# Kernel optimization log

Measured on AMD Instinct MI355X. Metric: run time of the kernel, lower is better.

Reference implementation:

```python
"""Hybrid chunk-causal streaming-encoder trunk: DEPTH layers of
[adaLN-modulated RMSNorm -> three parallel token mixers (forgetting attention,
multi-head latent attention, stick-breaking attention) -> per-branch projection
to D_MODEL -> per-channel sigmoid-gated merge -> output projection -> gated residual]
followed by [adaLN-modulated RMSNorm -> SwiGLU FFN -> gated residual], then a final RMSNorm.

Inputs:  x (BATCH, SEQ, D_MODEL) float32, c (BATCH, D_MODEL) float32,
         positions (BATCH, SEQ) int32 absolute frame indices, plus per-layer weights.
Output:  (BATCH, SEQ, D_MODEL).
"""
import jax, jax.numpy as jnp
from jax import lax
import numpy as np

D_MODEL = 1024
BATCH = 8
SEQ = 4096
DEPTH = 2

CHUNK = 64
Q_BLOCK = 128
EPS = 1e-6
HEAD_DIM = 64
FOX_HEADS = 8
FOX_W = FOX_HEADS * HEAD_DIM
SB_HEADS = 8
SB_W = SB_HEADS * HEAD_DIM
MLA_HEADS = 8
MLA_Q_RANK = 384
MLA_KV_RANK = 256
MLA_NOPE = 64
MLA_ROPE = 32
MLA_V = 64
MLA_W = MLA_HEADS * MLA_V
ROPE_BASE = 10000.0
N_BRANCH = 3
D_FF = -(-8 * D_MODEL // (3 * 256)) * 256

SPLIT_WIDTHS = (3 * FOX_W, FOX_HEADS, MLA_Q_RANK, MLA_KV_RANK, MLA_ROPE, 3 * SB_W, N_BRANCH * D_MODEL)
IN_WIDTH = int(sum(SPLIT_WIDTHS))
SPLIT_POINTS = [int(p) for p in np.cumsum(SPLIT_WIDTHS)[:-1]]


def rms_norm(x, g):
    xf = x.astype(jnp.float32)
    y = xf * lax.rsqrt(jnp.mean(xf * xf, axis=-1, keepdims=True) + EPS)
    return (y * g.astype(jnp.float32)).astype(x.dtype)


def rope_tables(positions, dim):
    half = dim // 2
    inv = ROPE_BASE ** (-jnp.arange(half, dtype=jnp.float32) / half)
    ang = positions.astype(jnp.float32)[..., None] * inv
    return jnp.cos(ang), jnp.sin(ang)


def apply_rope(x, cos, sin):
    x1, x2 = jnp.split(x.astype(jnp.float32), 2, axis=-1)
    out = jnp.concatenate([x1 * cos - x2 * sin, x1 * sin + x2 * cos], axis=-1)
    return out.astype(x.dtype)


def to_heads(t, n_heads):
    b, s, w = t.shape
    return t.reshape(b, s, n_heads, w // n_heads).transpose(0, 2, 1, 3)


def merge_heads(t):
    b, h, s, d = t.shape
    return t.transpose(0, 2, 1, 3).reshape(b, s, h * d)


def to_blocks(t):
    b, h, s = t.shape[:3]
    t = t.reshape((b, h, s // Q_BLOCK, Q_BLOCK) + t.shape[3:])
    return jnp.moveaxis(t, 2, 0)


def from_blocks(t):
    nb, b, h, qb = t.shape[:4]
    return jnp.moveaxis(t, 0, 2).reshape((b, h, nb * qb) + t.shape[4:])


def fox_attention(q, k, v, log_f):
    s = q.shape[2]
    scale = q.shape[-1] ** -0.5
    cum = jnp.cumsum(log_f, axis=-1)
    kpos = jnp.arange(s)
    starts = jnp.arange(s // Q_BLOCK) * Q_BLOCK

    def block(args):
        qb, fq, start = args
        qpos = start + jnp.arange(Q_BLOCK)
        logits = jnp.einsum('bhqd,bhkd->bhqk', qb, k, preferred_element_type=jnp.float32) * scale
        logits = logits + fq[..., None] - cum[..., None, :]
        logits = jnp.where(kpos[None, :] <= qpos[:, None], logits, -jnp.inf)
        p = jax.nn.softmax(logits, axis=-1)
        return jnp.einsum('bhqk,bhkd->bhqd', p.astype(v.dtype), v)

    return from_blocks(lax.map(block, (to_blocks(q), to_blocks(cum), starts)))


def mla_attention(q_nope, q_rope, k_nope, k_rope, v):
    s = q_nope.shape[2]
    scale = (MLA_NOPE + MLA_ROPE) ** -0.5
    kchunk = jnp.arange(s) // CHUNK
    starts = jnp.arange(s // Q_BLOCK) * Q_BLOCK

    def block(args):
        qn, qr, start = args
        qchunk = (start + jnp.arange(Q_BLOCK)) // CHUNK
        logits = (jnp.einsum('bhqn,bhkn->bhqk', qn, k_nope, preferred_element_type=jnp.float32)
                  + jnp.einsum('bhqr,bkr->bhqk', qr, k_rope, preferred_element_type=jnp.float32)) * scale
        logits = jnp.where(kchunk[None, :] <= qchunk[:, None], logits, -jnp.inf)
        p = jax.nn.softmax(logits, axis=-1)
        return jnp.einsum('bhqk,bhkv->bhqv', p.astype(v.dtype), v)

    return from_blocks(lax.map(block, (to_blocks(q_nope), to_blocks(q_rope), starts)))


def stick_breaking_attention(q, k, v):
    s = q.shape[2]
    scale = q.shape[-1] ** -0.5
    kpos = jnp.arange(s)
    starts = jnp.arange(s // Q_BLOCK) * Q_BLOCK

    def block(args):
        qb, start = args
        qpos = start + jnp.arange(Q_BLOCK)
        mask = kpos[None, :] < qpos[:, None]
        z = jnp.einsum('bhqd,bhkd->bhqk', qb, k, preferred_element_type=jnp.float32) * scale
        log_beta = jax.nn.log_sigmoid(z)
        log_keep = jnp.where(mask, jax.nn.log_sigmoid(-z), 0.0)
        suffix = lax.cumsum(log_keep, axis=3, reverse=True) - log_keep
        a = jnp.where(mask, jnp.exp(log_beta + suffix), 0.0)
        return jnp.einsum('bhqk,bhkd->bhqd', a.astype(v.dtype), v)

    return from_blocks(lax.map(block, (to_blocks(q), starts)))


def setup_inputs(seed: int = 0) -> dict:
    key = jax.random.key(seed)
    ks = jax.random.split(key, 24)

    def nrm(k, shape, fan_in, gain=1.0):
        return jax.random.normal(k, shape, jnp.float32) * (gain * fan_in ** -0.5)

    def gain(k, shape):
        return 1.0 + 0.1 * jax.random.normal(k, shape, jnp.float32)

    x = jax.random.normal(ks[0], (BATCH, SEQ, D_MODEL), jnp.float32)
    c = jax.random.normal(ks[1], (BATCH, D_MODEL), jnp.float32)
    offs = jax.random.randint(ks[2], (BATCH, 1), 0, 10000, dtype=jnp.int32)
    positions = jnp.arange(SEQ, dtype=jnp.int32)[None, :] + offs
    return {
        "x": x,
        "c": c,
        "positions": positions,
        "g_mix": gain(ks[3], (DEPTH, D_MODEL)),
        "w_ada": nrm(ks[4], (DEPTH, D_MODEL, 6 * D_MODEL), D_MODEL, 0.5),
        "b_ada": 0.01 * jax.random.normal(ks[5], (DEPTH, 6 * D_MODEL), jnp.float32),
        "w_in": nrm(ks[6], (DEPTH, D_MODEL, IN_WIDTH), D_MODEL),
        "b_fox_f": jax.random.uniform(ks[7], (DEPTH, FOX_HEADS), jnp.float32, 1.0, 5.0),
        "g_mla_q": gain(ks[8], (DEPTH, MLA_Q_RANK)),
        "w_mla_uq": nrm(ks[9], (DEPTH, MLA_Q_RANK, MLA_HEADS * (MLA_NOPE + MLA_ROPE)), MLA_Q_RANK),
        "g_mla_kv": gain(ks[10], (DEPTH, MLA_KV_RANK)),
        "w_mla_ukv": nrm(ks[11], (DEPTH, MLA_KV_RANK, MLA_HEADS * (MLA_NOPE + MLA_V)), MLA_KV_RANK),
        "w_o_fox": nrm(ks[12], (DEPTH, FOX_W, D_MODEL), FOX_W),
        "w_o_mla": nrm(ks[13], (DEPTH, MLA_W, D_MODEL), MLA_W),
        "w_o_sb": nrm(ks[14], (DEPTH, SB_W, D_MODEL), SB_W),
        "w_out": nrm(ks[15], (DEPTH, D_MODEL, D_MODEL), D_MODEL),
        "g_ffn": gain(ks[16], (DEPTH, D_MODEL)),
        "w_ffn_gate": nrm(ks[17], (DEPTH, D_MODEL, D_FF), D_MODEL),
        "w_ffn_up": nrm(ks[18], (DEPTH, D_MODEL, D_FF), D_MODEL),
        "w_ffn_down": nrm(ks[19], (DEPTH, D_FF, D_MODEL), D_FF),
        "g_final": gain(ks[20], (D_MODEL,)),
    }


def reference(x, c, positions, g_mix, w_ada, b_ada, w_in, b_fox_f, g_mla_q, w_mla_uq, g_mla_kv,
              w_mla_ukv, w_o_fox, w_o_mla, w_o_sb, w_out, g_ffn, w_ffn_gate, w_ffn_up, w_ffn_down,
              g_final):
    b, s, d = x.shape
    cos, sin = rope_tables(positions, MLA_ROPE)
    cond = jax.nn.silu(c)
    for l in range(DEPTH):
        mod = (cond @ w_ada[l] + b_ada[l]).reshape(b, 6, d)
        sh_a, sc_a, gt_a, sh_f, sc_f, gt_f = [mod[:, i, None, :] for i in range(6)]

        u = rms_norm(x, g_mix[l]) * (1 + sc_a) + sh_a
        proj = u @ w_in[l]
        fox_qkv, fox_f, mla_ql, mla_kvl, mla_kr, sb_qkv, gate_logit = jnp.split(proj, SPLIT_POINTS, axis=-1)

        fq, fk, fv = [to_heads(t, FOX_HEADS) for t in jnp.split(fox_qkv, 3, axis=-1)]
        log_f = jax.nn.log_sigmoid((fox_f + b_fox_f[l]).astype(jnp.float32)).transpose(0, 2, 1)
        y_fox = merge_heads(fox_attention(fq, fk, fv, log_f))

        cq = rms_norm(mla_ql, g_mla_q[l])
        q = to_heads(cq @ w_mla_uq[l], MLA_HEADS)
        q_nope = q[..., :MLA_NOPE]
        q_rope = apply_rope(q[..., MLA_NOPE:], cos[:, None], sin[:, None])
        ckv = rms_norm(mla_kvl, g_mla_kv[l])
        kv = to_heads(ckv @ w_mla_ukv[l], MLA_HEADS)
        k_nope, mla_v = kv[..., :MLA_NOPE], kv[..., MLA_NOPE:]
        k_rope = apply_rope(mla_kr, cos, sin)
        y_mla = merge_heads(mla_attention(q_nope, q_rope, k_nope, k_rope, mla_v))

        sq, sk, sv = [to_heads(t, SB_HEADS) for t in jnp.split(sb_qkv, 3, axis=-1)]
        y_sb = merge_heads(stick_breaking_attention(sq, sk, sv))

        g = jax.nn.sigmoid(gate_logit.astype(jnp.float32)).astype(x.dtype).reshape(b, s, N_BRANCH, d)
        merged = (g[:, :, 0] * (y_fox @ w_o_fox[l])
                  + g[:, :, 1] * (y_mla @ w_o_mla[l])
                  + g[:, :, 2] * (y_sb @ w_o_sb[l]))
        x = x + gt_a * (merged @ w_out[l])

        u = rms_norm(x, g_ffn[l]) * (1 + sc_f) + sh_f
        h = jax.nn.silu(u @ w_ffn_gate[l]) * (u @ w_ffn_up[l])
        x = x + gt_f * (h @ w_ffn_down[l])
    return rms_norm(x, g_final)
```

## Files before the change

kernel.hip:

```cpp
#include <hip/hip_runtime.h>
#include <hip/hip_cooperative_groups.h>
#include <cstdint>
#include <cstdio>
namespace cg = cooperative_groups;

#ifndef MEGA
#define MEGA 1
#endif

typedef unsigned short bf16_t;
typedef short bf16x8 __attribute__((ext_vector_type(8)));
typedef float f32x16 __attribute__((ext_vector_type(16)));
typedef float f32x4 __attribute__((ext_vector_type(4)));
typedef unsigned u32x2 __attribute__((ext_vector_type(2)));
#define DI __device__ __forceinline__
typedef unsigned u32x4 __attribute__((ext_vector_type(4)));
#define GLOAD16(dst, ptr) asm volatile("global_load_dwordx4 %0, %1, off" : "=v"(dst) : "v"(ptr))
#define GLOAD4(dst, ptr)  asm volatile("global_load_dword %0, %1, off" : "=v"(dst) : "v"(ptr))
#define MFMA(a, b, c) __builtin_amdgcn_mfma_f32_32x32x16_bf16((a), (b), (c), 0, 0, 0)

namespace pg8 {
#define PG8_LAS __attribute__((address_space(3)))
typedef unsigned short bf16_t;
typedef short bf16x8 __attribute__((ext_vector_type(8)));
// ... 135 lines not shown
#undef PG8_MMA
#undef PG8_WAIT_V
#undef PG8_WAIT_L
#undef PG8_BAR
#undef PG8_SCHED
}
}

constexpr int T_TOK = 32768;
constexpr int SEQ = 4096;
constexpr float LOG2E = 1.4426950408889634f;
constexpr float FOX_QS = 0.125f * 1.4426950408889634f;
constexpr float MLA_QS = 0.10206207261596575f * 1.4426950408889634f;
constexpr float EPS = 1e-6f;

constexpr size_t W_IN = 0, W_GATE = 4063232, W_UQ = 7208960, W_UKV = 7503872, W_OF = 7766016, W_OM = 8290304, W_OS = 8814592,
                 W_OUT = 9338880, W_FGU = 10387456, W_FD = 16154624, W_LAYER = 19038208;

constexpr int SMEM_BYTES = 2 * 74752 + 64 + 16;

struct Params {
    const float* x; const float* c; const int* pos;
    const float* g_mix; const float* w_ada; const float* b_ada; const float* w_in; const float* b_fox_f;
    const float* g_mla_q; const float* w_mla_uq; const float* g_mla_kv; const float* w_mla_ukv;
    const float* w_o_fox; const float* w_o_mla; const float* w_o_sb; const float* w_out;
    const float* g_ffn; const float* w_ffn_gate; const float* w_ffn_up; const float* w_ffn_down; const float* g_final;
    float* out;
    bf16_t* wt; float* mod; float* ropetab; float* logf; float* cum;
    bf16_t* u; bf16_t* qf; bf16_t* kf; bf16_t* vtf; bf16_t* qs; bf16_t* ks; bf16_t* vts;
    bf16_t* ql; bf16_t* kvl; bf16_t* kr; bf16_t* qn; bf16_t* qr; bf16_t* kn; bf16_t* vtm;
    bf16_t* merged; bf16_t* h;
    unsigned* bar; float* kmax;
    bf16_t* gs0; bf16_t* gs1; bf16_t* gs2;
};
typedef const __attribute__((address_space(4))) Params* KargPtr;
#if defined(__HIP_DEVICE_COMPILE__)
__device__ __forceinline__ KargPtr karg() { KargPtr pp = (KargPtr)__builtin_amdgcn_kernarg_segment_ptr(); asm volatile("" : "+s"(pp)); return pp; }
#else
__device__ __forceinline__ KargPtr karg() { return nullptr; }
#endif

__device__ double ROPE_POLY[11] = {-1.0 / 6, 1.0 / 120, -1.0 / 5040, 1.0 / 362880, -1.0 / 39916800,
    -0.5, 1.0 / 24, -1.0 / 720, 1.0 / 40320, -1.0 / 3628800, 1.0 / 479001600};
__device__ const float ROPE_INV[16] = {1.0f, 0.5623413324356079f, 0.3162277638912201f, 0.17782793939113617f, 0.10000000149011612f, 0.05623413249850273f,
    0.03162277489900589f, 0.017782794311642647f, 0.009999999776482582f, 0.005623413249850273f, 0.003162277629598975f, 0.0017782794311642647f,
    0.0010000000474974513f, 0.000562341301701963f, 0.0003162277571391314f, 0.00017782794020604342f};

typedef __bf16 bf16x2_t __attribute__((ext_vector_type(2)));
typedef float f32x2_t __attribute__((ext_vector_type(2)));
DI unsigned pack_bf16(float lo, float hi) { const f32x2_t v = {lo, hi}; const bf16x2_t b = __builtin_convertvector(v, bf16x2_t); return __builtin_bit_cast(unsigned, b); }
DI bf16_t f2bf(float x) { return (bf16_t)(pack_bf16(x, 0.f) & 0xffffu); }
DI int vhalf() { return __builtin_amdgcn_readfirstlane((int)(threadIdx.x >> 8)); }
DI int tidx() { int t = threadIdx.x & 255; asm volatile("" : "+v"(t)); return t; }
DI int bidx() { int t = __builtin_amdgcn_readfirstlane((int)(blockIdx.x * 2 + (threadIdx.x >> 8))); asm volatile("" : "+s"(t)); return t; }
DI int gdim() { int t = gridDim.x * 2; asm volatile("" : "+s"(t)); return t; }
constexpr int VSMEM = 74752;
constexpr int FLAGS_OFF = 2 * VSMEM;
DI float fexp2(float x) { return __builtin_amdgcn_exp2f(x); }
DI float flog2(float x) { return __builtin_amdgcn_logf(x); }
DI float frcp(float x) { return __builtin_amdgcn_rcpf(x); }
DI float sigmoidf_(float x) { return frcp(1.0f + fexp2(-x * LOG2E)); }

DI bool next_tile(int it, int MT, int NT, int& mt, int& nt) {
    const int perx = gdim() >> 3, xcd = bidx() & 7, slot = bidx() >> 3;
    const long L = ((long)it * 8 + xcd) * perx + slot;
    if (L >= (long)MT * NT) return false;
// ... 265 lines not shown
#pragma unroll
    for (int qi = 0; qi < 2; ++qi) { const float f = rs[wn * 64 + qi * 32 + r] * sc;
#pragma unroll
        for (int pi = 0; pi < 2; ++pi)
#pragma unroll
            for (int i = 0; i < 16; ++i) acc[pi][qi][i] *= f; }
}
DI void scale_acc_p(f32x16 (&acc)[2][2], const float* rs) {
    const int lane = tidx() & 63, wm = tidx() >> 7, hh = lane >> 5;
#pragma unroll
    for (int pi = 0; pi < 2; ++pi)
#pragma unroll
        for (int g = 0; g < 4; ++g) { const f32x4 f = *(const f32x4*)(rs + wm * 64 + pi * 32 + 8 * g + 4 * hh);
#pragma unroll
            for (int qi = 0; qi < 2; ++qi)
#pragma unroll
                for (int e = 0; e < 4; ++e) acc[pi][qi][4 * g + e] *= f[e]; }
}

DI int map_col(int map, int n) {
    switch (map) {
    case 1:
        if (n < 1024) return n;
        if (n < 2048) return 2216 + (n - 1024);
        if (n < 2432) return 1544 + (n - 2048);
        if (n < 2688) return 1928 + (n - 2432);
        if (n < 2816) { const int c = n - 2688; if (c < 16) return 2184 + c; if (c < 32) return 2200 + (c - 16); if (c < 40) return 1536 + (c - 32); return -1; }
        if (n < 3328) return 1024 + (n - 2816);
        if (n < 3840) return 3240 + (n - 3328);
        return -1;
    case 2: return 3752 + n;
    case 3:
        if (n < 512) return (n >> 6) * 96 + (n & 63);
        { const int cc = n - 512, tt = cc >> 7, c7 = cc & 127, wn = c7 >> 6, ni = (c7 >> 5) & 1, c = c7 & 31; const int head = tt * 4 + wn * 2 + (c >> 4); return head * 96 + 64 + ni * 16 + (c & 15); }
    case 4:
        if (n < 512) return (n >> 6) * 128 + (n & 63);
        { const int n2 = n - 512; return (n2 >> 6) * 128 + 64 + (n2 & 63); }
    case 5: return (n >> 5) * 16 + (n & 15);
    default: return n;
    }
}

DI void transpose_tile(const float* __restrict__ src, const float* __restrict__ src2, int ld, int K, bf16_t* __restrict__ dst, int map, const float* __restrict__ kscale, int n0, int k0, float* tile) {
    const int tid = tidx(), tx = tid & 63, ty = tid >> 6;
    const int sc = map_col(map, n0 + tx);
    if (map == 5 && (((n0 + tx) >> 4) & 1)) src = src2;
    const int scc = sc < 0 ? 0 : sc;
    const float* sp = src + (size_t)(k0 + ty) * ld + scc;
    float vals[16];
#pragma unroll
    for (int j = 0; j < 16; ++j) vals[j] = sp[(size_t)(4 * j) * ld];
    if (kscale) {
#pragma unroll
        for (int j = 0; j < 16; ++j) vals[j] *= kscale[k0 + ty + 4 * j];
    }
#pragma unroll
    for (int j = 0; j < 16; ++j) tile[(ty + 4 * j) * 65 + tx] = sc < 0 ? 0.f : vals[j];
    __syncthreads();
    const int n = tid >> 2, kq = (tid & 3) * 16;
    unsigned wv[8];
#pragma unroll
    for (int j = 0; j < 8; ++j) wv[j] = pack_bf16(tile[(kq + 2 * j) * 65 + n], tile[(kq + 2 * j + 1) * 65 + n]);
    uint4* d = (uint4*)(dst + (size_t)(n0 + n) * K + k0 + kq);
    d[0] = make_uint4(wv[0], wv[1], wv[2], wv[3]);
    d[1] = make_uint4(wv[4], wv[5], wv[6], wv[7]);
    __syncthreads();
}
// ... 220 lines not shown
            for (int n = 0; n < 2; ++n) {
                const int col = u.pn * 256 + bj * 128 + wc * 32 + n * 16 + fq * 4;
                const pg8::f32x4 g4 = *(const pg8::f32x4*)(gt + col);
                pg8::f32x4 xv[2][4];
#pragma unroll
                for (int ai = 0; ai < 2; ++ai)
#pragma unroll
                    for (int m = 0; m < 4; ++m) xv[ai][m] = *(const pg8::f32x4*)(xin + (size_t)(row0 + ai * 128 + m * 16) * 1024 + col);
#pragma unroll
                for (int ai = 0; ai < 2; ++ai)
#pragma unroll
                    for (int m = 0; m < 4; ++m) *(pg8::f32x4*)(xout + (size_t)(row0 + ai * 128 + m * 16) * 1024 + col) = xv[ai][m] + g4 * acc[ai][bj][m][n];
            }
    }
};
template <class Epi, bool NAT = false>
DI void big_gemm(const bf16_t* A, const bf16_t* Bt, int N, int K, const Epi& E, unsigned char* smem) {
    __syncthreads();
    pg8::StaticOrder S; S.init(T_TOK, N, (int)gridDim.x, (int)blockIdx.x);
    pg8::Gemm g; g.A = A; g.Bt = Bt; g.M = T_TOK; g.N = N; g.K = K;
    pg8::gemm_phase<Epi, pg8::StaticOrder, true, true, NAT>((PG8_LAS unsigned char*)smem, g, S, E);
    __syncthreads();
}

DI void phase_inproj(KargPtr p, int l, unsigned char* smem_phys) {
    const bf16_t* W = p->wt + (size_t)l * W_LAYER + W_IN;
    { EpiInprojA E; E.qf = p->qf; E.kf = p->kf; E.qs = p->qs; E.ks = p->ks; E.ql = p->ql; E.kvl = p->kvl; E.kr = p->kr; E.logf = p->logf; E.ropetab = p->ropetab; E.bfox = p->b_fox_f + l * 8;
      big_gemm<EpiInprojA, false>(p->u, W, 2816, 1024, E, smem_phys); }
    { EpiInprojV E; E.vtf = p->vtf; E.vts = p->vts;
      big_gemm<EpiInprojV, true>(p->u, W + (size_t)2816 * 1024, 1024, 1024, E, smem_phys); }
}

DI void phase_mla_up(KargPtr p, int l, unsigned char* smem) {
    const int tid = tidx(), lane = tid & 63, w = tid >> 6, wm = w >> 1, wn = w & 1, r = lane & 31, hh = lane >> 5;
    float* rs = (float*)(smem + 73728);
    const bf16_t* WQ = p->wt + (size_t)l * W_LAYER + W_UQ;
    const bf16_t* WKV = p->wt + (size_t)l * W_LAYER + W_UKV;
    for (int it = 0;; ++it) {
        const int L = it * gdim() + bidx(); if (L >= 3584) break;
        int mt, nt; if (L < 1536) { mt = L / 6; nt = L % 6; } else { mt = (L - 1536) >> 3; nt = 6 + ((L - 1536) & 7); }
        const int m0 = mt * 128, b = m0 >> 12, s0 = m0 & 4095;
        const bool isq = nt < 6;
        const int K = isq ? 384 : 256;
        const bf16_t* A = (isq ? p->ql : p->kvl) + (size_t)m0 * K;
        __syncthreads();
        {
            const int row = tid >> 1, half = tid & 1; const int hk = K >> 1;
            const uint4* ar = (const uint4*)(A + (size_t)row * K + half * hk);
            float ss = 0.f;
#pragma unroll 8
            for (int j = 0; j < (hk >> 3); ++j) {
                const uint4 v = ar[j];
                const unsigned uu[4] = {v.x, v.y, v.z, v.w};
#pragma unroll
                for (int e = 0; e < 4; ++e) { const float lo = __uint_as_float(uu[e] << 16), hi = __uint_as_float(uu[e] & 0xffff0000u); ss += lo * lo + hi * hi; }
            }
            ss += __shfl_xor(ss, 1);
            if (half == 0) rs[row] = rsqrtf(ss / (float)K + EPS);
        }
        __syncthreads();
        f32x16 acc[2][2]; zero_acc(acc);
        if (isq) {
            const bf16_t* Bw = WQ + (size_t)nt * 128 * 384;
            if (nt < 4) {
                gemm_mainloop<64>(Bw, 384, A, 384, 384, acc, smem);
                scale_acc_q(acc, rs, MLA_QS);
                stage_store_128(acc, p->qn + (size_t)m0 * 512 + nt * 128, 512, smem);
            } else {
                gemm_mainloop<64>(A, 384, Bw, 384, 384, acc, smem);
                const int tt = nt - 4; const int head = tt * 4 + wn * 2 + (r >> 4), ii = r & 15;
                const float* __restrict__ rt = p->ropetab; bf16_t* __restrict__ qrp = p->qr;
#pragma unroll
                for (int mi = 0; mi < 2; ++mi) {
                    const int rbase = wm * 64 + mi * 32 + 4 * hh;
                    f32x2_t cs[16];
#pragma unroll
                    for (int i = 0; i < 16; ++i) cs[i] = *(const f32x2_t*)(rt + 2 * ((m0 + rbase + 8 * (i >> 2) + (i & 3)) * 16 + ii));
#pragma unroll
                    for (int i = 0; i < 16; ++i) {
                        const int row = rbase + 8 * (i >> 2) + (i & 3);
                        const int t = m0 + row; const float sc = rs[row] * MLA_QS;
                        const float x1 = acc[mi][0][i] * sc, x2 = acc[mi][1][i] * sc;
                        qrp[t * 256 + head * 32 + ii] = f2bf(x1 * cs[i][0] - x2 * cs[i][1]);
                        qrp[t * 256 + head * 32 + 16 + ii] = f2bf(x1 * cs[i][1] + x2 * cs[i][0]);
                    }
                }
                __syncthreads(); __syncthreads();
            }
        } else {
            const int n2 = nt - 6;
            const bf16_t* Bw = WKV + (size_t)n2 * 128 * 256;
            if (n2 < 4) {
                gemm_mainloop<64>(Bw, 256, A, 256, 256, acc, smem);
                scale_acc_q(acc, rs, 1.0f);
                stage_store_128(acc, p->kn + (size_t)m0 * 512 + n2 * 128, 512, smem);
            } else {
                gemm_mainloop<64>(A, 256, Bw, 256, 256, acc, smem);
                scale_acc_p(acc, rs);
                stage_store_vt(acc, p->vtm, b, (n2 - 4) * 128, s0, smem);
            }
        }
    }
    __syncthreads();
    float* fs = (float*)smem;
    for (int bh = bidx(); bh < 64; bh += gdim()) {
        const f32x4* src = (const f32x4*)(p->logf + (size_t)bh * SEQ + tid * 16);
        f32x4 v[4];
        float run = 0.f;
#pragma unroll
        for (int j = 0; j < 4; ++j) { v[j] = src[j];
#pragma unroll
            for (int e = 0; e < 4; ++e) { run += v[j][e]; v[j][e] = run; } }
        float incl = run;
#pragma unroll
        for (int o = 1; o < 64; o <<= 1) { const float tv = __shfl_up(incl, o); if (lane >= o) incl += tv; }
        if (lane == 63) fs[w] = incl;
        __syncthreads();
        float pre = incl - run;
        for (int ww = 0; ww < w; ++ww) pre += fs[ww];
        f32x4* dst = (f32x4*)(p->cum + (size_t)bh * SEQ + tid * 16);
#pragma unroll
        for (int j = 0; j < 4; ++j) { f32x4 o;
#pragma unroll
            for (int e = 0; e < 4; ++e) o[e] = v[j][e] + pre; dst[j] = o; }
        __syncthreads();
        {
            const bf16_t* kp = p->kf + (size_t)(bh >> 3) * SEQ * 512 + (bh & 7) * 64 + (size_t)tid * 16 * 512;
            float mx = 0.f;
            for (int rr = 0; rr < 16; ++rr) {
                const uint4* q4 = (const uint4*)(kp + (size_t)rr * 512);
                uint4 vv[8];
#pragma unroll
                for (int c = 0; c < 8; ++c) vv[c] = q4[c];
                float ss = 0.f;
// ... 12 lines not shown
        }
    }
}

template <int TYPE>
DI void attn_item(KargPtr p, int b, int h, int qb, unsigned char* smem) {
    constexpr int DK = (TYPE == 1) ? 96 : (TYPE == 0 ? 80 : 64), KS = DK / 16, KROWB = (DK + 8) * 2, VROWB = 144;
    constexpr int KBYTES = 64 * KROWB, VBYTES = 64 * VROWB, BUFB = KBYTES + VBYTES + 256;
    const int tid = tidx(), lane = tid & 63, w = tid >> 6, r = lane & 31, hh = lane >> 5;
    const int q0 = qb * 128, qw = q0 + 32 * w, myq = qw + r;
    const size_t tokq = (size_t)b * SEQ + myq;
    unsigned* flags = (unsigned*)(smem - vhalf() * VSMEM + FLAGS_OFF);
    const int w8 = vhalf() * 4 + w;

    bf16x8 qfrag[KS];
    if (TYPE == 1) {
#pragma unroll
        for (int ks = 0; ks < 4; ++ks) qfrag[ks] = *(const bf16x8*)(p->qn + tokq * 512 + h * 64 + ks * 16 + hh * 8);
#pragma unroll
        for (int ks = 4; ks < KS; ++ks) qfrag[ks] = *(const bf16x8*)(p->qr + tokq * 256 + h * 32 + (ks - 4) * 16 + hh * 8);
    } else {
        const bf16_t* qg = (TYPE == 0 ? p->qf : p->qs) + tokq * 512 + h * 64;
#pragma unroll
        for (int ks = 0; ks < 4; ++ks) qfrag[ks] = *(const bf16x8*)(qg + ks * 16 + hh * 8);
        if (TYPE == 0) { const u32x4 one3 = hh == 0 ? (u32x4){0x3F803F80u, 0x00003F80u, 0u, 0u} : (u32x4){0u, 0u, 0u, 0u}; qfrag[KS - 1] = __builtin_bit_cast(bf16x8, one3); }
    }
    const bf16_t* Kg = (TYPE == 0 ? p->kf : TYPE == 1 ? p->kn : p->ks) + (size_t)b * SEQ * 512 + h * 64;
    const bf16_t* Vg = (TYPE == 0 ? p->vtf : TYPE == 1 ? p->vtm : p->vts) + (size_t)(b * 8 + h) * 64 * SEQ;
    const bf16_t* Krg = p->kr + (size_t)b * SEQ * 32;
    const float* cumg = p->cum + (size_t)(b * 8 + h) * SEQ;

    const int ntiles = 2 * qb + 2;
    u32x4 rk0A, rk1A, rv0A, rv1A, rkrA, rk0B, rk1B, rv0B, rv1B, rkrB; float rckA = 0.f, rckB = 0.f;
    rkrA = (u32x4){0u, 0u, 0u, 0u}; rkrB = rkrA;
    const int ldrow = tid >> 3, ldch = tid & 7;
    const int vpos = 16 * (ldch >> 1) + 4 * (ldch & 1);
#define LOAD_TILE(S, KT_) do { \
        const int k0_ = (KT_) * 64; \
        GLOAD16(rk0##S, Kg + (size_t)(k0_ + ldrow) * 512 + ldch * 8); \
        GLOAD16(rk1##S, Kg + (size_t)(k0_ + 32 + ldrow) * 512 + ldch * 8); \
        GLOAD16(rv0##S, Vg + (size_t)k0_ * 64 + ldrow * 64 + ldch * 8); \
        GLOAD16(rv1##S, Vg + (size_t)k0_ * 64 + (32 + ldrow) * 64 + ldch * 8); \
        if (TYPE == 1) GLOAD16(rkr##S, Krg + (size_t)(k0_ + (tid >> 2)) * 32 + (tid & 3) * 8); \
        if (TYPE == 0) GLOAD4(rck##S, cumg + k0_ + (tid & 63)); \
    } while (0)
#define WAIT_ALL(S) asm volatile("s_waitcnt vmcnt(0)" : "+v"(rk0##S), "+v"(rk1##S), "+v"(rv0##S), "+v"(rv1##S), "+v"(rkr##S), "+v"(rck##S))
#define WAIT_OLD(S) do { if (TYPE == 2) asm volatile("s_waitcnt vmcnt(4)" : "+v"(rk0##S), "+v"(rk1##S), "+v"(rv0##S), "+v"(rv1##S), "+v"(rkr##S), "+v"(rck##S)); \
        else asm volatile("s_waitcnt vmcnt(5)" : "+v"(rk0##S), "+v"(rk1##S), "+v"(rv0##S), "+v"(rv1##S), "+v"(rkr##S), "+v"(rck##S)); } while (0)
#define STORE_TILE(S, BUF_) do { \
        unsigned char* kb_ = smem + (BUF_) * BUFB; unsigned char* vb_ = kb_ + KBYTES; \
        *(u32x4*)(kb_ + ldrow * KROWB + ldch * 16) = rk0##S; \
        *(u32x4*)(kb_ + (32 + ldrow) * KROWB + ldch * 16) = rk1##S; \
        { u32x2 lo, hi; lo.x = rv0##S.x; lo.y = rv0##S.y; hi.x = rv0##S.z; hi.y = rv0##S.w; \
          *(u32x2*)(vb_ + ldrow * VROWB + vpos * 2) = lo; *(u32x2*)(vb_ + ldrow * VROWB + (vpos + 8) * 2) = hi; } \
        { u32x2 lo, hi; lo.x = rv1##S.x; lo.y = rv1##S.y; hi.x = rv1##S.z; hi.y = rv1##S.w; \
          *(u32x2*)(vb_ + (32 + ldrow) * VROWB + vpos * 2) = lo; *(u32x2*)(vb_ + (32 + ldrow) * VROWB + (vpos + 8) * 2) = hi; } \
        if (TYPE == 1) *(u32x4*)(kb_ + (tid >> 2) * KROWB + 128 + (tid & 3) * 16) = rkr##S; \
        if (TYPE == 0) { if (tid < 64) { \
            const float c_ = -rck##S * LOG2E; \
            const unsigned h_ = pack_bf16(c_, 0.f) & 0xffffu; const float r1_ = c_ - __uint_as_float(h_ << 16); \
            const unsigned m_ = pack_bf16(r1_, 0.f) & 0xffffu; const float r2_ = r1_ - __uint_as_float(m_ << 16); \
            const unsigned l_ = pack_bf16(r2_, 0.f) & 0xffffu; \
            *(u32x4*)(kb_ + tid * KROWB + 128) = (u32x4){h_ | (m_ << 16), l_, 0u, 0u}; \
            *(u32x4*)(kb_ + tid * KROWB + 144) = (u32x4){0u, 0u, 0u, 0u}; \
            if (tid == 63) *(float*)(vb_ + VBYTES) = c_; } } \
    } while (0)
#define TILE_OF(J_) ((TYPE != 1) ? (ntiles - 1 - ((J_) < ntiles ? (J_) : ntiles - 1)) : ((J_) < ntiles ? (J_) : ntiles - 1))

    f32x16 o0, o1;
#pragma unroll
    for (int i = 0; i < 16; ++i) { o0[i] = 0.f; o1[i] = 0.f; }
    float m = -1e30f, lsum = 0.f, carry = 0.f;
    bool wdone = false;
    float qbound = 0.f;
    if (TYPE == 0) {
        float ss = 0.f;
#pragma unroll
        for (int ks = 0; ks < 4; ++ks) { const u32x4 qq = __builtin_bit_cast(u32x4, qfrag[ks]);
#pragma unroll
            for (int e = 0; e < 4; ++e) { const float lo = __uint_as_float(qq[e] << 16), hi = __uint_as_float(qq[e] & 0xffff0000u); ss += lo * lo + hi * hi; } }
        ss += __shfl_xor(ss, 32);
        qbound = sqrtf(ss) * 1.01f * p->kmax[b * 8 + h];
    }

    auto compute = [&](const int kt, const int buf) __attribute__((always_inline)) {
        const unsigned char* kb = smem + buf * BUFB; const unsigned char* vb = kb + KBYTES;
        const int k0 = kt * 64;
        bool need;
        if (TYPE == 0) {
            if (!wdone && k0 <= qw + 31) wdone = (__all(qbound + *(const float*)(vb + VBYTES) - m < -150.f) != 0);
            need = (k0 <= qw + 31) && !wdone;
        }
        else if (TYPE == 1) need = (k0 <= qw);
        else need = (k0 <= qw + 30) && !wdone;
        if (need) {
            f32x16 s0, s1;
#pragma unroll
// ... 130 lines not shown
        SB_FLAGS(n + 1);
        __syncthreads();
        if (SB_DONE(n + 1)) break;
    }
    asm volatile("s_waitcnt vmcnt(0)" : "+v"(rk0A), "+v"(rk1A), "+v"(rv0A), "+v"(rv1A), "+v"(rkrA), "+v"(rckA), "+v"(rk0B), "+v"(rk1B), "+v"(rv0B), "+v"(rv1B), "+v"(rkrB), "+v"(rckB));
    float inv = 1.0f;
    if (TYPE != 2) { const float lt = lsum + __shfl_xor(lsum, 32); inv = frcp(lt); }
    bf16_t* yg = (TYPE == 0 ? p->qf : TYPE == 1 ? p->qn : p->qs) + tokq * 512 + h * 64;
#pragma unroll
    for (int g = 0; g < 4; ++g) {
        u32x2 a, c2;
        a.x = pack_bf16(o0[4 * g] * inv, o0[4 * g + 1] * inv); a.y = pack_bf16(o0[4 * g + 2] * inv, o0[4 * g + 3] * inv);
        c2.x = pack_bf16(o1[4 * g] * inv, o1[4 * g + 1] * inv); c2.y = pack_bf16(o1[4 * g + 2] * inv, o1[4 * g + 3] * inv);
        *(u32x2*)(yg + 8 * g + 4 * hh) = a;
        *(u32x2*)(yg + 32 + 8 * g + 4 * hh) = c2;
    }
}

DI void phase_attn(KargPtr p, unsigned char* smem) {
    for (int idx = bidx(); idx < 6144; idx += gdim()) {
        if (idx < 4096) {
            const int j = idx >> 9, g = (idx >> 7) & 3, rem = idx & 127, bh = ((rem & 63) + 13 * j) & 63;
            const int qb = 31 - 4 * j - ((j & 1) ? 3 - g : g);
            const int type = ((rem >> 6) + j) & 1;
            if (type == 0) attn_item<0>(p, bh >> 3, bh & 7, qb, smem);
            else attn_item<1>(p, bh >> 3, bh & 7, qb, smem);
        } else {
            const int j = idx - 4096; const int qb = 31 - (j >> 6), bh = j & 63;
            attn_item<2>(p, bh >> 3, bh & 7, qb, smem);
        }
    }
}

struct EpiGate {
    static constexpr bool PERM = false, AFTER_DRAIN = false;
    bf16_t* gs0; bf16_t* gs1;
    __device__ __forceinline__ void operator()(const pg8::f32x4 (&acc)[2][2][4][2], const pg8::Unit& u, int wr, int wc, int fr, int fq) const {
        const int br = u.pn >> 2;
        bf16_t* dst = (br == 0 ? gs0 : gs1 + (size_t)(br - 1) * T_TOK * 1024) + (u.pn & 3) * 256 + wc * 32 + fq * 4;
        const int row0 = u.pm * 256 + wr * 64 + fr;
#pragma unroll
        for (int ai = 0; ai < 2; ++ai)
#pragma unroll
            for (int m = 0; m < 4; ++m) {
                bf16_t* rowp = dst + (size_t)(row0 + ai * 128 + m * 16) * 1024;
#pragma unroll
                for (int bj = 0; bj < 2; ++bj)
#pragma unroll
                    for (int n = 0; n < 2; ++n) { const pg8::f32x4 v = acc[ai][bj][m][n]; u32x2 pk; pk.x = pack_bf16(sigmoidf_(v[0]), sigmoidf_(v[1])); pk.y = pack_bf16(sigmoidf_(v[2]), sigmoidf_(v[3])); *(u32x2*)(rowp + bj * 128 + n * 16) = pk; }
            }
    }
};
DI void phase_gate(KargPtr p, int l, unsigned char* smem_phys) {
    EpiGate E; E.gs0 = p->gs0; E.gs1 = p->gs1;
    big_gemm<EpiGate, false>(p->u, p->wt + (size_t)l * W_LAYER + W_GATE, 3072, 1024, E, smem_phys);
}
DI void phase_merge(KargPtr p, int l, unsigned char* smem) {
    const int tid = tidx(), lane = tid & 63, w = tid >> 6, wm = w >> 1, wn = w & 1, r = lane & 31, hh = lane >> 5;
    const bf16_t* WL = p->wt + (size_t)l * W_LAYER;
    for (int it = 0;; ++it) {
        int mt, nt; if (!next_tile(it, 256, 8, mt, nt)) break;
        const int m0 = mt * 128;
        f32x16 mer[2][2]; zero_acc(mer);
#pragma unroll 1
        for (int br = 0; br < 3; ++br) {
            f32x16 acc[2][2]; zero_acc(acc);
// ... 22 lines not shown
                    }
        }
        stage_store_128(mer, p->merged + (size_t)m0 * 1024 + nt * 128, 1024, smem);
    }
}

DI void phase_outproj(KargPtr p, int l, unsigned char* smem_phys) {
    EpiResidual E; E.xin = (l == 0) ? p->x : p->out; E.xout = p->out; E.modl = p->mod + (size_t)l * 8 * 6144; E.gidx = 2;
    big_gemm(p->merged, p->wt + (size_t)l * W_LAYER + W_OUT, 1024, 1024, E, smem_phys);
}
DI void phase_ffn_up(KargPtr p, int l, unsigned char* smem_phys) {
    EpiFfnUp E; E.h = p->h;
    big_gemm(p->u, p->wt + (size_t)l * W_LAYER + W_FGU, 5632, 1024, E, smem_phys);
}
DI void phase_ffn_down(KargPtr p, int l, unsigned char* smem_phys) {
    EpiResidual E; E.xin = p->out; E.xout = p->out; E.modl = p->mod + (size_t)l * 8 * 6144; E.gidx = 5;
    big_gemm(p->h, p->wt + (size_t)l * W_LAYER + W_FD, 1024, 2816, E, smem_phys);
}

DI void run_phase(int ph, int l, unsigned char* smem_phys) {
#ifdef ONLY_PH
    if (ph != ONLY_PH) return;
#endif
    KargPtr p = karg();
    unsigned char* smem = smem_phys + vhalf() * VSMEM;
    switch (ph) {
    case 0: phase_prep(p, smem); break;
    case 1: phase_norm((l == 0) ? p->x : p->out, p->g_mix + l * 1024, p->mod + (size_t)l * 8 * 6144, 0, 1, p->u); break;
    case 2: phase_inproj(p, l, smem_phys); break;
    case 3: phase_mla_up(p, l, smem); break;
    case 4: phase_attn(p, smem); break;
    case 5: phase_merge(p, l, smem); break;
    case 12: phase_gate(p, l, smem_phys); break;
    case 6: phase_outproj(p, l, smem_phys); break;
    case 7: phase_norm(p->out, p->g_ffn + l * 1024, p->mod + (size_t)l * 8 * 6144, 3, 4, p->u); break;
    case 8: phase_ffn_up(p, l, smem_phys); break;
    case 9: phase_ffn_down(p, l, smem_phys); break;
    default: phase_final(p); break;
    }
}

#define XB_TMO      128
#define XB_XCNT(j)  (256  + 64 * (j))
#define XB_XSUB(j)  (1280 + 64 * (j))
#define XB_XGEN(j)  (2304 + 64 * (j))
#define XB_TOP      3328
#define XB_TOPGEN   3392
#define XCD_BAR_WORDS 3456
#define XB_SPIN_CAP (1u << 20)
#define LAS __attribute__((address_space(3)))
DI unsigned xb_ld(unsigned* p)              { return __hip_atomic_load(p, __ATOMIC_RELAXED, __HIP_MEMORY_SCOPE_AGENT); }
DI unsigned xb_add(unsigned* p, unsigned v) { return __hip_atomic_fetch_add(p, v, __ATOMIC_RELAXED, __HIP_MEMORY_SCOPE_AGENT); }
DI unsigned xb_xcc_id() { return (unsigned)__builtin_amdgcn_s_getreg((3 << 11) | 20) & 0xFu; }
#define XB_SPIN(cond, bar) do { unsigned _sp = 0; while (cond) { __builtin_amdgcn_s_sleep(1); \
    if ((++_sp & 255u) == 0u) { if (xb_ld(&(bar)[XB_TMO])) break; if (_sp > XB_SPIN_CAP) { atomicAdd(&(bar)[XB_TMO], 1u); break; } } } } while (0)
struct XcdBarrier { unsigned* bar; unsigned x; volatile LAS unsigned* st; };
DI XcdBarrier xcd_barrier_post(unsigned* bar, volatile LAS unsigned* st) {
    XcdBarrier b; b.bar = bar; b.x = xb_xcc_id(); b.st = st;
    if (threadIdx.x == 0) (void)xb_add(&bar[XB_XCNT(b.x)], 1u);
    return b;
}
DI void xcd_barrier_complete(unsigned* bar, unsigned x, unsigned& nloc, unsigned& nx) {
    const unsigned G = gridDim.x * gridDim.y * gridDim.z;
    unsigned sum, cnt, mine, sp = 0u;
    for (;;) {
        sum = 0u; cnt = 0u; mine = 0u;
// ... 11 lines not shown
    if (threadIdx.x == 0) {
        unsigned* bar = b.bar;
        __builtin_amdgcn_s_waitcnt(0);
        unsigned nloc = b.st[0], nx = b.st[1];
        if (nloc == 0u) { xcd_barrier_complete(bar, b.x, nloc, nx); b.st[0] = nloc; b.st[1] = nx; }
        const unsigned old = xb_add(&bar[XB_XSUB(b.x)], 1u);
        const unsigned gen = old / nloc;
        if (old + 1u == (gen + 1u) * nloc) {
            __builtin_amdgcn_fence(__ATOMIC_RELEASE, "agent");
            asm volatile("s_waitcnt vmcnt(0)" ::: "memory");
            const unsigned og = xb_add(&bar[XB_TOP], 1u);
            const unsigned tg = og / nx;
            if (og + 1u == (tg + 1u) * nx) xb_add(&bar[XB_TOPGEN], 1u);
            else XB_SPIN(xb_ld(&bar[XB_TOPGEN]) == tg, bar);
            __builtin_amdgcn_fence(__ATOMIC_ACQUIRE, "agent");
            xb_add(&bar[XB_XGEN(b.x)], 1u);
            asm volatile("s_waitcnt vmcnt(0)" ::: "memory");
        } else {
            XB_SPIN(xb_ld(&bar[XB_XGEN(b.x)]) == gen, bar);
            __builtin_amdgcn_fence(__ATOMIC_ACQUIRE, "agent");
            asm volatile("s_waitcnt vmcnt(0)" ::: "memory");
        }
    }
    __syncthreads();
}

#if MEGA
__global__ void __launch_bounds__(512, 2) __attribute__((amdgpu_waves_per_eu(2, 2))) mega_kernel(Params p) {
    extern __shared__ __attribute__((aligned(16))) unsigned char smem[];
    cg::grid_group grid = cg::this_grid();
    volatile LAS unsigned* st = (volatile LAS unsigned*)(smem + SMEM_BYTES - 16);
    if (threadIdx.x == 0) { st[0] = 0u; st[1] = 0u; }
    __syncthreads();
    const XcdBarrier xb = xcd_barrier_post(karg()->bar, st);
    run_phase(0, 0, smem);
    grid.sync();
#pragma unroll 1
    for (int l = 0; l < 2; ++l) {
#pragma unroll 1
        for (int ph = 1; ph <= 9; ++ph) {
            if (ph == 5) { run_phase(12, l, smem); xcd_barrier(xb); }
            run_phase(ph, l, smem); xcd_barrier(xb);
#ifdef DBL_PH
            if (ph == DBL_PH) { run_phase(ph, l, smem); xcd_barrier(xb); }
#endif
        }
    }
    run_phase(10, 0, smem);
}
#else
__global__ void __launch_bounds__(512, 2) __attribute__((amdgpu_waves_per_eu(2, 2))) phase_kernel(Params p, int ph, int l) {
    extern __shared__ __attribute__((aligned(16))) unsigned char smem[];
    run_phase(ph, l, smem);
}
#endif

extern "C" void kernel_launch(void* const* d_in, const int* in_sizes, int n_in, void* d_out, int out_size, void* d_ws, size_t ws_size, hipStream_t stream) {
    (void)in_sizes; (void)n_in; (void)out_size;
    Params p{};
    p.x = (const float*)d_in[0]; p.c = (const float*)d_in[1]; p.pos = (const int*)d_in[2];
    p.g_mix = (const float*)d_in[3]; p.w_ada = (const float*)d_in[4]; p.b_ada = (const float*)d_in[5]; p.w_in = (const float*)d_in[6]; p.b_fox_f = (const float*)d_in[7];
    p.g_mla_q = (const float*)d_in[8]; p.w_mla_uq = (const float*)d_in[9]; p.g_mla_kv = (const float*)d_in[10]; p.w_mla_ukv = (const float*)d_in[11];
    p.w_o_fox = (const float*)d_in[12]; p.w_o_mla = (const float*)d_in[13]; p.w_o_sb = (const float*)d_in[14]; p.w_out = (const float*)d_in[15];
    p.g_ffn = (const float*)d_in[16]; p.w_ffn_gate = (const float*)d_in[17]; p.w_ffn_up = (const float*)d_in[18]; p.w_ffn_down = (const float*)d_in[19]; p.g_final = (const float*)d_in[20];
    p.out = (float*)d_out;
    unsigned char* ws = (unsigned char*)d_ws; size_t off = 0;
    auto take = [&](size_t bytes) { unsigned char* q = ws + off; off += (bytes + 255) & ~(size_t)255; return q; };
    p.bar = (unsigned*)take(16384);
    p.kmax = (float*)take(256);
    p.wt = (bf16_t*)take(2 * W_LAYER * 2);
    p.mod = (float*)take(2 * 8 * 6144 * 4);
    p.ropetab = (float*)take((size_t)T_TOK * 16 * 2 * 4);
    p.logf = (float*)take((size_t)64 * SEQ * 4);
    p.cum = (float*)take((size_t)64 * SEQ * 4);
    p.u = (bf16_t*)take((size_t)T_TOK * 1024 * 2);
    p.qf = (bf16_t*)take((size_t)T_TOK * 512 * 2);
    p.kf = (bf16_t*)take((size_t)T_TOK * 512 * 2);
    p.vtf = (bf16_t*)take((size_t)T_TOK * 512 * 2);
    p.qs = (bf16_t*)take((size_t)T_TOK * 512 * 2);
    p.ks = (bf16_t*)take((size_t)T_TOK * 512 * 2);
    p.vts = (bf16_t*)take((size_t)T_TOK * 512 * 2);
    p.qn = (bf16_t*)take((size_t)T_TOK * 512 * 2);
    p.ql = (bf16_t*)take((size_t)T_TOK * 384 * 2);
    p.kvl = (bf16_t*)take((size_t)T_TOK * 256 * 2);
    p.kr = (bf16_t*)take((size_t)T_TOK * 32 * 2);
    p.qr = (bf16_t*)take((size_t)T_TOK * 256 * 2);
    p.kn = (bf16_t*)take((size_t)T_TOK * 512 * 2);
    p.vtm = (bf16_t*)take((size_t)T_TOK * 512 * 2);
    (void)take((size_t)8 << 20);
    p.gs0 = p.ks;
    p.gs1 = p.ql;
    p.gs2 = p.ql + (size_t)T_TOK * 1024;
    p.merged = p.kf;
    p.h = p.qf;
    if (off > ws_size) { fprintf(stderr, "kernel_launch: workspace too small: need %zu, have %zu\n", off, ws_size); return; }

#if MEGA
    static int grid_blocks = 0;
    if (!grid_blocks) {
        int dev = 0, cus = 0, per_cu = 0;
        (void)hipGetDevice(&dev);
        (void)hipDeviceGetAttribute(&cus, hipDeviceAttributeMultiprocessorCount, dev);
// ... 21 lines not shown
```

Baseline: 4.745 ms.

## Move MLA up-projections onto the shared big-GEMM pipeline with precomputed row norms

The MLA up-projection phase previously ran its own 128x128 gemm_mainloop tiles, with the RMS row scale computed inside each tile. Now phase_mla_up only computes per-row rsqrt norms for ql and kvl into global buffers. A new phase runs three big_gemm calls (Uq, Ukv-K, Ukv-V) with epilogues that apply the norm scale, rope and the V transpose. This adds a grid barrier and changes the weight column mapping, and is meant to reuse the tuned pg8 GEMM kernel instead of the slower custom tile loop. A few zero-init tweaks and a barrier-struct macro were also added.

```diff
diff --git a/kernel.hip b/kernel.hip
--- a/kernel.hip
+++ b/kernel.hip
@@ -191,6 +191,7 @@
     bf16_t* merged; bf16_t* h;
     unsigned* bar; float* kmax;
     bf16_t* gs0; bf16_t* gs1; bf16_t* gs2;
+    float* rsq; float* rskv;
 };
 typedef const __attribute__((address_space(4))) Params* KargPtr;
 #if defined(__HIP_DEVICE_COMPILE__)
@@ -522,7 +523,7 @@
     case 2: return 3752 + n;
     case 3:
         if (n < 512) return (n >> 6) * 96 + (n & 63);
-        { const int cc = n - 512, tt = cc >> 7, c7 = cc & 127, wn = c7 >> 6, ni = (c7 >> 5) & 1, c = c7 & 31; const int head = tt * 4 + wn * 2 + (c >> 4); return head * 96 + 64 + ni * 16 + (c & 15); }
+        { const int n2 = n - 512; return (n2 >> 5) * 96 + 64 + (n2 & 31); }
     case 4:
         if (n < 512) return (n >> 6) * 128 + (n & 63);
         { const int n2 = n - 512; return (n2 >> 6) * 128 + 64 + (n2 & 63); }
@@ -809,74 +810,24 @@
 }
 
 DI void phase_mla_up(KargPtr p, int l, unsigned char* smem) {
-    const int tid = tidx(), lane = tid & 63, w = tid >> 6, wm = w >> 1, wn = w & 1, r = lane & 31, hh = lane >> 5;
-    float* rs = (float*)(smem + 73728);
-    const bf16_t* WQ = p->wt + (size_t)l * W_LAYER + W_UQ;
-    const bf16_t* WKV = p->wt + (size_t)l * W_LAYER + W_UKV;
-    for (int it = 0;; ++it) {
-        const int L = it * gdim() + bidx(); if (L >= 3584) break;
-        int mt, nt; if (L < 1536) { mt = L / 6; nt = L % 6; } else { mt = (L - 1536) >> 3; nt = 6 + ((L - 1536) & 7); }
-        const int m0 = mt * 128, b = m0 >> 12, s0 = m0 & 4095;
-        const bool isq = nt < 6;
-        const int K = isq ? 384 : 256;
-        const bf16_t* A = (isq ? p->ql : p->kvl) + (size_t)m0 * K;
-        __syncthreads();
-        {
-            const int row = tid >> 1, half = tid & 1; const int hk = K >> 1;
-            const uint4* ar = (const uint4*)(A + (size_t)row * K + half * hk);
-            float ss = 0.f;
-#pragma unroll 8
-            for (int j = 0; j < (hk >> 3); ++j) {
-                const uint4 v = ar[j];
-                const unsigned uu[4] = {v.x, v.y, v.z, v.w};
-#pragma unroll
-                for (int e = 0; e < 4; ++e) { const float lo = __uint_as_float(uu[e] << 16), hi = __uint_as_float(uu[e] & 0xffff0000u); ss += lo * lo + hi * hi; }
-            }
-            ss += __shfl_xor(ss, 1);
-            if (half == 0) rs[row] = rsqrtf(ss / (float)K + EPS);
+    const int tid = tidx(), lane = tid & 63, w = tid >> 6;
+    (void)l;
+    for (int row = (bidx() * 4 + w) * 2; row < T_TOK; row += gdim() * 8) {
+        float sq[2], skv[2];
+#pragma unroll
+        for (int k = 0; k < 2; ++k) {
+            uint4 a = make_uint4(0, 0, 0, 0), c = make_uint4(0, 0, 0, 0);
+            if (lane < 48) a = *(const uint4*)(p->ql + (size_t)(row + k) * 384 + lane * 8);
+            if (lane < 32) c = *(const uint4*)(p->kvl + (size_t)(row + k) * 256 + lane * 8);
+            const unsigned ua[4] = {a.x, a.y, a.z, a.w}, uc[4] = {c.x, c.y, c.z, c.w};
+            float s1 = 0.f, s2 = 0.f;
+#pragma unroll
+            for (int e = 0; e < 4; ++e) { float lo = __uint_as_float(ua[e] << 16), hi = __uint_as_float(ua[e] & 0xffff0000u); s1 += lo * lo + hi * hi;
+                                          lo = __uint_as_float(uc[e] << 16); hi = __uint_as_float(uc[e] & 0xffff0000u); s2 += lo * lo + hi * hi; }
+            sq[k] = wave_sum(s1); skv[k] = wave_sum(s2);
         }
-        __syncthreads();
-        f32x16 acc[2][2]; zero_acc(acc);
-        if (isq) {
-            const bf16_t* Bw = WQ + (size_t)nt * 128 * 384;
-            if (nt < 4) {
-                gemm_mainloop<64>(Bw, 384, A, 384, 384, acc, smem);
-                scale_acc_q(acc, rs, MLA_QS);
-                stage_store_128(acc, p->qn + (size_t)m0 * 512 + nt * 128, 512, smem);
-            } else {
-                gemm_mainloop<64>(A, 384, Bw, 384, 384, acc, smem);
-                const int tt = nt - 4; const int head = tt * 4 + wn * 2 + (r >> 4), ii = r & 15;
-                const float* __restrict__ rt = p->ropetab; bf16_t* __restrict__ qrp = p->qr;
-#pragma unroll
-                for (int mi = 0; mi < 2; ++mi) {
-                    const int rbase = wm * 64 + mi * 32 + 4 * hh;
-                    f32x2_t cs[16];
-#pragma unroll
-                    for (int i = 0; i < 16; ++i) cs[i] = *(const f32x2_t*)(rt + 2 * ((m0 + rbase + 8 * (i >> 2) + (i & 3)) * 16 + ii));
-#pragma unroll
-                    for (int i = 0; i < 16; ++i) {
-                        const int row = rbase + 8 * (i >> 2) + (i & 3);
-                        const int t = m0 + row; const float sc = rs[row] * MLA_QS;
-                        const float x1 = acc[mi][0][i] * sc, x2 = acc[mi][1][i] * sc;
-                        qrp[t * 256 + head * 32 + ii] = f2bf(x1 * cs[i][0] - x2 * cs[i][1]);
-                        qrp[t * 256 + head * 32 + 16 + ii] = f2bf(x1 * cs[i][1] + x2 * cs[i][0]);
-                    }
-                }
-                __syncthreads(); __syncthreads();
-            }
-        } else {
-            const int n2 = nt - 6;
-            const bf16_t* Bw = WKV + (size_t)n2 * 128 * 256;
-            if (n2 < 4) {
-                gemm_mainloop<64>(Bw, 256, A, 256, 256, acc, smem);
-                scale_acc_q(acc, rs, 1.0f);
-                stage_store_128(acc, p->kn + (size_t)m0 * 512 + n2 * 128, 512, smem);
-            } else {
-                gemm_mainloop<64>(A, 256, Bw, 256, 256, acc, smem);
-                scale_acc_p(acc, rs);
-                stage_store_vt(acc, p->vtm, b, (n2 - 4) * 128, s0, smem);
-            }
-        }
+        if (lane == 0) { p->rsq[row] = rsqrtf(sq[0] * (1.0f / 384.0f) + EPS); p->rsq[row + 1] = rsqrtf(sq[1] * (1.0f / 384.0f) + EPS);
+                         p->rskv[row] = rsqrtf(skv[0] * (1.0f / 256.0f) + EPS); p->rskv[row + 1] = rsqrtf(skv[1] * (1.0f / 256.0f) + EPS); }
     }
     __syncthreads();
     float* fs = (float*)smem;
@@ -955,7 +906,7 @@
 
     const int ntiles = 2 * qb + 2;
     u32x4 rk0A, rk1A, rv0A, rv1A, rkrA, rk0B, rk1B, rv0B, rv1B, rkrB; float rckA = 0.f, rckB = 0.f;
-    rkrA = (u32x4){0u, 0u, 0u, 0u}; rkrB = rkrA;
+    { unsigned z_ = 0u; asm volatile("" : "+v"(z_)); rkrA = (u32x4){z_, z_, z_, z_}; rkrB = rkrA; }
     const int ldrow = tid >> 3, ldch = tid & 7;
     const int vpos = 16 * (ldch >> 1) + 4 * (ldch & 1);
 #define LOAD_TILE(S, KT_) do { \
@@ -985,7 +936,7 @@
             const unsigned m_ = pack_bf16(r1_, 0.f) & 0xffffu; const float r2_ = r1_ - __uint_as_float(m_ << 16); \
             const unsigned l_ = pack_bf16(r2_, 0.f) & 0xffffu; \
             *(u32x4*)(kb_ + tid * KROWB + 128) = (u32x4){h_ | (m_ << 16), l_, 0u, 0u}; \
-            *(u32x4*)(kb_ + tid * KROWB + 144) = (u32x4){0u, 0u, 0u, 0u}; \
+            { unsigned z_ = 0u; asm volatile("" : "+v"(z_)); *(u32x4*)(kb_ + tid * KROWB + 144) = (u32x4){z_, z_, z_, z_}; }        \
             if (tid == 63) *(float*)(vb_ + VBYTES) = c_; } } \
     } while (0)
 #define TILE_OF(J_) ((TYPE != 1) ? (ntiles - 1 - ((J_) < ntiles ? (J_) : ntiles - 1)) : ((J_) < ntiles ? (J_) : ntiles - 1))
@@ -1182,6 +1133,90 @@
     }
 }
 
+struct EpiUq {
+    static constexpr bool PERM = false, AFTER_DRAIN = false;
+    bf16_t* qn; bf16_t* qr; const float* rs; const float* ropetab;
+    __device__ __forceinline__ void operator()(const pg8::f32x4 (&acc)[2][2][4][2], const pg8::Unit& u, int wr, int wc, int fr, int fq) const {
+        const int row0 = u.pm * 256 + wr * 64 + fr;
+#pragma unroll
+        for (int ai = 0; ai < 2; ++ai)
+#pragma unroll
+            for (int m = 0; m < 4; ++m) {
+                const int t = row0 + ai * 128 + m * 16;
+                const float sc = rs[t] * MLA_QS;
+                if (u.pn < 2) {
+                    bf16_t* rowp = qn + (size_t)t * 512 + u.pn * 256 + wc * 32 + fq * 4;
+#pragma unroll
+                    for (int bj = 0; bj < 2; ++bj)
+#pragma unroll
+                        for (int n = 0; n < 2; ++n) { const pg8::f32x4 v = acc[ai][bj][m][n] * sc; u32x2 pk; pk.x = pack_bf16(v[0], v[1]); pk.y = pack_bf16(v[2], v[3]); *(u32x2*)(rowp + bj * 128 + n * 16) = pk; }
+                } else {
+                    const pg8::f32x4 ca = *(const pg8::f32x4*)(ropetab + 2 * (t * 16 + fq * 4)), cb = *(const pg8::f32x4*)(ropetab + 2 * (t * 16 + fq * 4) + 4);
+                    const float co[4] = {ca[0], ca[2], cb[0], cb[2]}, si[4] = {ca[1], ca[3], cb[1], cb[3]};
+#pragma unroll
+                    for (int bj = 0; bj < 2; ++bj) {
+                        const pg8::f32x4 x1 = acc[ai][bj][m][0] * sc, x2 = acc[ai][bj][m][1] * sc;
+                        float o1[4], o2[4];
+#pragma unroll
+                        for (int j = 0; j < 4; ++j) { o1[j] = x1[j] * co[j] - x2[j] * si[j]; o2[j] = x1[j] * si[j] + x2[j] * co[j]; }
+                        u32x2 p1, p2; p1.x = pack_bf16(o1[0], o1[1]); p1.y = pack_bf16(o1[2], o1[3]); p2.x = pack_bf16(o2[0], o2[1]); p2.y = pack_bf16(o2[2], o2[3]);
+                        bf16_t* hp = qr + (size_t)t * 256 + (bj * 4 + wc) * 32 + fq * 4;
+                        *(u32x2*)hp = p1; *(u32x2*)(hp + 16) = p2;
+                    }
+                }
+            }
+    }
+};
+struct EpiUkvK {
+    static constexpr bool PERM = false, AFTER_DRAIN = false;
+    bf16_t* kn; const float* rs;
+    __device__ __forceinline__ void operator()(const pg8::f32x4 (&acc)[2][2][4][2], const pg8::Unit& u, int wr, int wc, int fr, int fq) const {
+        const int row0 = u.pm * 256 + wr * 64 + fr;
+#pragma unroll
+        for (int ai = 0; ai < 2; ++ai)
+#pragma unroll
+            for (int m = 0; m < 4; ++m) {
+                const int t = row0 + ai * 128 + m * 16;
+                const float sc = rs[t];
+                bf16_t* rowp = kn + (size_t)t * 512 + u.pn * 256 + wc * 32 + fq * 4;
+#pragma unroll
+                for (int bj = 0; bj < 2; ++bj)
+#pragma unroll
+                    for (int n = 0; n < 2; ++n) { const pg8::f32x4 v = acc[ai][bj][m][n] * sc; u32x2 pk; pk.x = pack_bf16(v[0], v[1]); pk.y = pack_bf16(v[2], v[3]); *(u32x2*)(rowp + bj * 128 + n * 16) = pk; }
+            }
+    }
+};
+struct EpiUkvV {
+    static constexpr bool PERM = false, AFTER_DRAIN = false;
+    bf16_t* vtm; const float* rs;
+    __device__ __forceinline__ void operator()(const pg8::f32x4 (&acc)[2][2][4][2], const pg8::Unit& u, int wr, int wc, int fr, int fq) const {
+        const int row0 = u.pm * 256 + wr * 64 + fq * 4, b = row0 >> 12, s0 = row0 & 4095;
+        const int cv0 = u.pn * 256 + wc * 32 + fr;
+#pragma unroll
+        for (int ai = 0; ai < 2; ++ai)
+#pragma unroll
+            for (int m = 0; m < 4; ++m) {
+                const int sq = s0 + ai * 128 + m * 16;
+                const pg8::f32x4 sc4 = *(const pg8::f32x4*)(rs + row0 + ai * 128 + m * 16);
+#pragma unroll
+                for (int bj = 0; bj < 2; ++bj)
+#pragma unroll
+                    for (int n = 0; n < 2; ++n) {
+                        const int cv = cv0 + bj * 128 + n * 16;
+                        const pg8::f32x4 v = acc[ai][bj][m][n] * sc4; u32x2 pk; pk.x = pack_bf16(v[0], v[1]); pk.y = pack_bf16(v[2], v[3]);
+                        *(u32x2*)(vtm + (size_t)(b * 8 + (cv >> 6)) * SEQ * 64 + (cv & 63) * 64 + (size_t)(sq >> 6) * 4096 + (sq & 63)) = pk;
+                    }
+            }
+    }
+};
+DI void phase_mla_gemm(KargPtr p, int l, unsigned char* smem_phys) {
+    const bf16_t* WQ = p->wt + (size_t)l * W_LAYER + W_UQ;
+    const bf16_t* WKV = p->wt + (size_t)l * W_LAYER + W_UKV;
+    { EpiUq E; E.qn = p->qn; E.qr = p->qr; E.rs = p->rsq; E.ropetab = p->ropetab; big_gemm<EpiUq, false>(p->ql, WQ, 768, 384, E, smem_phys); }
+    { EpiUkvK E; E.kn = p->kn; E.rs = p->rskv; big_gemm<EpiUkvK, false>(p->kvl, WKV, 512, 256, E, smem_phys); }
+    { EpiUkvV E; E.vtm = p->vtm; E.rs = p->rskv; big_gemm<EpiUkvV, true>(p->kvl, WKV + (size_t)512 * 256, 512, 256, E, smem_phys); }
+}
+
 struct EpiGate {
     static constexpr bool PERM = false, AFTER_DRAIN = false;
     bf16_t* gs0; bf16_t* gs1;
@@ -1270,6 +1305,7 @@
     case 4: phase_attn(p, smem); break;
     case 5: phase_merge(p, l, smem); break;
     case 12: phase_gate(p, l, smem_phys); break;
+    case 13: phase_mla_gemm(p, l, smem_phys); break;
     case 6: phase_outproj(p, l, smem_phys); break;
     case 7: phase_norm(p->out, p->g_ffn + l * 1024, p->mod + (size_t)l * 8 * 6144, 3, 4, p->u); break;
     case 8: phase_ffn_up(p, l, smem_phys); break;
@@ -1347,13 +1383,15 @@
     volatile LAS unsigned* st = (volatile LAS unsigned*)(smem + SMEM_BYTES - 16);
     if (threadIdx.x == 0) { st[0] = 0u; st[1] = 0u; }
     __syncthreads();
-    const XcdBarrier xb = xcd_barrier_post(karg()->bar, st);
+    (void)xcd_barrier_post(karg()->bar, st);
+#define xb (XcdBarrier{karg()->bar, xb_xcc_id(), (volatile LAS unsigned*)(smem + SMEM_BYTES - 16)})
     run_phase(0, 0, smem);
     grid.sync();
 #pragma unroll 1
     for (int l = 0; l < 2; ++l) {
 #pragma unroll 1
         for (int ph = 1; ph <= 9; ++ph) {
+            if (ph == 4) { run_phase(13, l, smem); xcd_barrier(xb); }
             if (ph == 5) { run_phase(12, l, smem); xcd_barrier(xb); }
             run_phase(ph, l, smem); xcd_barrier(xb);
 #ifdef DBL_PH
@@ -1383,6 +1421,8 @@
     auto take = [&](size_t bytes) { unsigned char* q = ws + off; off += (bytes + 255) & ~(size_t)255; return q; };
     p.bar = (unsigned*)take(16384);
     p.kmax = (float*)take(256);
+    p.rsq = (float*)take((size_t)T_TOK * 4);
+    p.rskv = (float*)take((size_t)T_TOK * 4);
     p.wt = (bf16_t*)take(2 * W_LAYER * 2);
     p.mod = (float*)take(2 * 8 * 6144 * 4);
     p.ropetab = (float*)take((size_t)T_TOK * 16 * 2 * 4);
```

New measurement: 4.701 ms. About the same (-0.9%).
